# Kernel tuning notes

Measured on AMD Instinct MI355X. Metric: run time of the kernel, lower is better.

Reference implementation:

```python
import math
import jax
import jax.numpy as jnp
from jax import lax

D_MODEL = 1024
BATCH = 32
SEQ = 2048
DEPTH = 4

CHUNK = 64
N_BRANCH = 4
BRANCH_WIDTH = D_MODEL // N_BRANCH
RET_HEADS = 4
RET_DV = BRANCH_WIDTH // RET_HEADS
RET_DK = RET_DV // 2
ATT_HEADS = 4
ATT_DH = BRANCH_WIDTH // ATT_HEADS
ATT_LEFT_CHUNKS = 8
ATT_MAX_REL = 128
GLA_HEADS = 4
GLA_DV = BRANCH_WIDTH // GLA_HEADS
GLA_DK = GLA_DV // 2
GLA_GATE_RANK = 16
GLA_GATE_TAU = 16.0
S5_GROUP = 16
S5_GROUPS = BRANCH_WIDTH // S5_GROUP
S5_STATE = 64
D_FF = ((8 * D_MODEL // 3 + 255) // 256) * 256
DEEPNORM_ALPHA = (2.0 * DEPTH) ** 0.25
DEEPNORM_BETA = (8.0 * DEPTH) ** -0.25
LN_EPS = 1e-5
IN_SIZES = (
    RET_HEADS * RET_DK, RET_HEADS * RET_DK, RET_HEADS * RET_DV, RET_HEADS * RET_DV,
    ATT_HEADS * ATT_DH, ATT_HEADS * ATT_DH, ATT_HEADS * ATT_DH,
    GLA_HEADS * GLA_DK, GLA_HEADS * GLA_DK, GLA_HEADS * GLA_DV, GLA_HEADS * GLA_DV,
    GLA_GATE_RANK,
    BRANCH_WIDTH,
)
IN_WIDTH = sum(IN_SIZES)


def _split_cols(h, sizes):
    out, start = [], 0
    for s in sizes:
        out.append(h[..., start:start + s])
        start += s
    return out


def _layer_norm(x, g, b):
    xf = x.astype(jnp.float32)
    mu = jnp.mean(xf, axis=-1, keepdims=True)
    var = jnp.mean(jnp.square(xf - mu), axis=-1, keepdims=True)
    y = (xf - mu) * lax.rsqrt(var + LN_EPS) * g.astype(jnp.float32) + b.astype(jnp.float32)
    return y.astype(x.dtype)


def _head_norm(o):
    mu = jnp.mean(o, axis=-1, keepdims=True)
    var = jnp.mean(jnp.square(o - mu), axis=-1, keepdims=True)
    return (o - mu) * lax.rsqrt(var + LN_EPS)


def _rotary(x, pos):
    half = x.shape[-1] // 2
    inv = 1.0 / (10000.0 ** (jnp.arange(half, dtype=jnp.float32) / half))
    ang = pos.astype(jnp.float32)[:, None] * inv[None, :]
    cos = jnp.cos(ang)[None, :, None, :]
    sin = jnp.sin(ang)[None, :, None, :]
    x1, x2 = x[..., :half], x[..., half:]
    return jnp.concatenate([x1 * cos - x2 * sin, x1 * sin + x2 * cos], axis=-1)


def _retention(q, k, v, g):
    bsz, seq = q.shape[:2]
    nc = seq // CHUNK
    pos = jnp.arange(seq)
    qf = _rotary(q.astype(jnp.float32).reshape(bsz, seq, RET_HEADS, RET_DK), pos)
    kf = _rotary(k.astype(jnp.float32).reshape(bsz, seq, RET_HEADS, RET_DK), pos) * RET_DK ** -0.5
    vf = v.astype(jnp.float32)
    log_g = jnp.log(1.0 - 2.0 ** (-5.0 - jnp.arange(RET_HEADS, dtype=jnp.float32)))
    j = jnp.arange(CHUNK, dtype=jnp.float32)
    d_intra = jnp.exp(log_g[:, None, None] * jnp.abs(j[:, None] - j[None, :]))
    xi = jnp.exp(log_g[None, :] * (j[:, None] + 1.0))
    zeta = jnp.exp(log_g[None, :] * (CHUNK - 1.0 - j[:, None]))
    decay_chunk = jnp.exp(log_g * CHUNK)
    qc = qf.reshape(bsz, nc, CHUNK, RET_HEADS, RET_DK)
    kc = kf.reshape(bsz, nc, CHUNK, RET_HEADS, RET_DK)
    vc = vf.reshape(bsz, nc, CHUNK, RET_HEADS, RET_DV)
    s = jnp.einsum('bnqhd,bnkhd->bnhqk', qc, kc) * d_intra
    o_intra = jnp.einsum('bnhqk,bnkhe->bnqhe', s, vc)
    upd = jnp.einsum('bnkhd,bnkhe->bnhde', kc * zeta[None, None, :, :, None], vc)

    def step(state, u):
        return decay_chunk[None, :, None, None] * state + u, state

    init = jnp.zeros((bsz, RET_HEADS, RET_DK, RET_DV), jnp.float32)
    _, r_prev = lax.scan(step, init, jnp.moveaxis(upd, 1, 0))
    r_prev = jnp.moveaxis(r_prev, 0, 1)
    o_cross = jnp.einsum('bnqhd,bnhde->bnqhe', qc * xi[None, None, :, :, None], r_prev)
    o = _head_norm(o_intra + o_cross).reshape(bsz, seq, RET_HEADS * RET_DV)
    return (jax.nn.silu(g.astype(jnp.float32)) * o).astype(q.dtype)


def _chunk_attention(q, k, v, rel_bias):
    bsz, seq = q.shape[:2]
    nc = seq // CHUNK
    left = ATT_LEFT_CHUNKS * CHUNK
    band = left + CHUNK
    qf = q.astype(jnp.float32).reshape(bsz, seq, ATT_HEADS, ATT_DH) * ATT_DH ** -0.5
    kp = jnp.pad(k.astype(jnp.float32).reshape(bsz, seq, ATT_HEADS, ATT_DH), ((0, 0), (left, 0), (0, 0), (0, 0)))
    vp = jnp.pad(v.astype(jnp.float32).reshape(bsz, seq, ATT_HEADS, ATT_DH), ((0, 0), (left, 0), (0, 0), (0, 0)))
    jq = jnp.arange(CHUNK)[:, None]
    pk = jnp.arange(band)[None, :]
    rel = jnp.clip(left + jq - pk, -ATT_MAX_REL, ATT_MAX_REL) + ATT_MAX_REL
    bias = rel_bias.astype(jnp.float32)[:, rel]

    def one_chunk(i):
        start = i * CHUNK
        qi = lax.dynamic_slice_in_dim(qf, start, CHUNK, axis=1)
        ki = lax.dynamic_slice_in_dim(kp, start, band, axis=1)
        vi = lax.dynamic_slice_in_dim(vp, start, band, axis=1)
        s = jnp.einsum('bqhd,bkhd->bhqk', qi, ki) + bias[None]
        valid = (start - left + jnp.arange(band)) >= 0
        s = jnp.where(valid[None, None, None, :], s, -1e30)
        p = jax.nn.softmax(s, axis=-1)
        return jnp.einsum('bhqk,bkhd->bqhd', p, vi)

    o = lax.map(one_chunk, jnp.arange(nc))
    return jnp.moveaxis(o, 0, 1).reshape(bsz, seq, ATT_HEADS * ATT_DH).astype(q.dtype)


def _gla(q, k, v, r, a_lr, w_a_up, b_a):
    bsz, seq = q.shape[:2]
    nc = seq // CHUNK
    shp_k = (bsz, nc, CHUNK, GLA_HEADS, GLA_DK)
    qc = q.astype(jnp.float32).reshape(shp_k) * GLA_DK ** -0.5
    kc = k.astype(jnp.float32).reshape(shp_k)
    vc = v.astype(jnp.float32).reshape(bsz, nc, CHUNK, GLA_HEADS, GLA_DV)
    z = a_lr.astype(jnp.float32) @ w_a_up.astype(jnp.float32) + b_a.astype(jnp.float32)
    log_a = (jax.nn.log_sigmoid(z) / GLA_GATE_TAU).reshape(shp_k)
    cum = jnp.cumsum(log_a, axis=2)
    last = cum[:, :, -1:]
    k_dec = kc * jnp.exp(last - cum)
    upd = jnp.einsum('bnchk,bnchv->bnhkv', k_dec, vc)
    g_chunk = jnp.exp(last[:, :, 0])

    def combine(a, b):
        ga, ua = a
        gb, ub = b
        return ga * gb, gb[..., None] * ua + ub

    _, states = lax.associative_scan(combine, (g_chunk, upd), axis=1)
    o = jnp.einsum('bnchk,bnhkv->bnchv', qc, states)
    o = _head_norm(o).reshape(bsz, seq, GLA_HEADS * GLA_DV)
    return (jax.nn.silu(r.astype(jnp.float32)) * o).astype(q.dtype)


def _s5(u, lam_re, lam_im, log_dt, b_re, b_im, c_re, c_im, d_skip, w_glu, b_glu):
    bsz, seq = u.shape[:2]
    f32 = jnp.float32
    uf = u.astype(f32).reshape(bsz, seq, S5_GROUPS, S5_GROUP)
    lr, li = lam_re.astype(f32), lam_im.astype(f32)
    dt = jnp.exp(log_dt.astype(f32))[:, None]
    mag = jnp.exp(lr * dt)
    ab_re, ab_im = mag * jnp.cos(li * dt), mag * jnp.sin(li * dt)
    den = lr * lr + li * li
    nr, ni = ab_re - 1.0, ab_im
    coef_re = (nr * lr + ni * li) / den
    coef_im = (ni * lr - nr * li) / den
    br, bi = b_re.astype(f32), b_im.astype(f32)
    bb_re = coef_re[..., None] * br - coef_im[..., None] * bi
    bb_im = coef_re[..., None] * bi + coef_im[..., None] * br
    bu_re = jnp.einsum('bsgi,gpi->bsgp', uf, bb_re)
    bu_im = jnp.einsum('bsgi,gpi->bsgp', uf, bb_im)
    a_re = jnp.broadcast_to(ab_re, bu_re.shape)
    a_im = jnp.broadcast_to(ab_im, bu_im.shape)

    def combine(e1, e2):
        a1r, a1i, b1r, b1i = e1
        a2r, a2i, b2r, b2i = e2
        return (a2r * a1r - a2i * a1i, a2r * a1i + a2i * a1r,
                a2r * b1r - a2i * b1i + b2r, a2r * b1i + a2i * b1r + b2i)

    _, _, xr, xim = lax.associative_scan(combine, (a_re, a_im, bu_re, bu_im), axis=1)
    y = jnp.einsum('gip,bsgp->bsgi', c_re.astype(f32), xr) - jnp.einsum('gip,bsgp->bsgi', c_im.astype(f32), xim)
    y = y.reshape(bsz, seq, BRANCH_WIDTH) + d_skip.astype(f32) * uf.reshape(bsz, seq, BRANCH_WIDTH)
    y = jax.nn.gelu(y)
    y = y * jax.nn.sigmoid(y @ w_glu.astype(f32) + b_glu.astype(f32))
    return y.astype(u.dtype)


def setup_inputs(seed: int = 0) -> dict:
    key = jax.random.key(seed)
    ks = jax.random.split(key, 28)
    f32 = jnp.float32

    def nrm(k, shape, scale):
        return jax.random.normal(k, shape, f32) * scale

    n_idx = jnp.arange(S5_STATE, dtype=f32)
    gp = (DEPTH, S5_GROUPS, S5_STATE)
    return {
        'x': nrm(ks[0], (BATCH, SEQ, D_MODEL), 1.0),
        'w_in': nrm(ks[1], (DEPTH, D_MODEL, IN_WIDTH), D_MODEL ** -0.5),
        'gla_w_a': nrm(ks[2], (DEPTH, GLA_GATE_RANK, GLA_HEADS * GLA_DK), GLA_GATE_RANK ** -0.5),
        'gla_b_a': nrm(ks[3], (DEPTH, GLA_HEADS * GLA_DK), 0.1),
        'att_rel_bias': nrm(ks[4], (DEPTH, ATT_HEADS, 2 * ATT_MAX_REL + 1), 0.1),
        's5_lambda_re': -0.5 + nrm(ks[5], gp, 0.01),
        's5_lambda_im': math.pi * n_idx + nrm(ks[6], gp, 0.01),
        's5_log_dt': jax.random.uniform(ks[7], (DEPTH, S5_GROUPS), f32, math.log(1e-3), math.log(1e-1)),
        's5_b_re': nrm(ks[8], (DEPTH, S5_GROUPS, S5_STATE, S5_GROUP), (2.0 * S5_GROUP) ** -0.5),
        's5_b_im': nrm(ks[9], (DEPTH, S5_GROUPS, S5_STATE, S5_GROUP), (2.0 * S5_GROUP) ** -0.5),
        's5_c_re': nrm(ks[10], (DEPTH, S5_GROUPS, S5_GROUP, S5_STATE), S5_STATE ** -0.5),
        's5_c_im': nrm(ks[11], (DEPTH, S5_GROUPS, S5_GROUP, S5_STATE), S5_STATE ** -0.5),
        's5_d': nrm(ks[12], (DEPTH, BRANCH_WIDTH), 1.0),
        's5_w_glu': nrm(ks[13], (DEPTH, BRANCH_WIDTH, BRANCH_WIDTH), BRANCH_WIDTH ** -0.5),
        's5_b_glu': nrm(ks[14], (DEPTH, BRANCH_WIDTH), 0.02),
        'w_gate': nrm(ks[15], (DEPTH, N_BRANCH, D_MODEL, D_MODEL), D_MODEL ** -0.5),
        'b_gate': nrm(ks[16], (DEPTH, N_BRANCH, D_MODEL), 0.02),
        'w_branch': nrm(ks[17], (DEPTH, N_BRANCH, BRANCH_WIDTH, D_MODEL), BRANCH_WIDTH ** -0.5),
        'w_out': nrm(ks[18], (DEPTH, D_MODEL, D_MODEL), D_MODEL ** -0.5 * DEEPNORM_BETA),
        'ln1_g': 1.0 + nrm(ks[19], (DEPTH, D_MODEL), 0.02),
        'ln1_b': nrm(ks[20], (DEPTH, D_MODEL), 0.02),
        'w_ffn_gate': nrm(ks[21], (DEPTH, D_MODEL, D_FF), D_MODEL ** -0.5),
        'w_ffn_up': nrm(ks[22], (DEPTH, D_MODEL, D_FF), D_MODEL ** -0.5),
        'w_ffn_down': nrm(ks[23], (DEPTH, D_FF, D_MODEL), D_FF ** -0.5 * DEEPNORM_BETA),
        'ln2_g': 1.0 + nrm(ks[24], (DEPTH, D_MODEL), 0.02),
        'ln2_b': nrm(ks[25], (DEPTH, D_MODEL), 0.02),
    }


def reference(x, w_in, gla_w_a, gla_b_a, att_rel_bias, s5_lambda_re, s5_lambda_im, s5_log_dt,
              s5_b_re, s5_b_im, s5_c_re, s5_c_im, s5_d, s5_w_glu, s5_b_glu, w_gate, b_gate,
              w_branch, w_out, ln1_g, ln1_b, w_ffn_gate, w_ffn_up, w_ffn_down, ln2_g, ln2_b):
# ... rest of the reference not shown
```

## Files before the change

kernel.hip:

```cpp
#include <hip/hip_runtime.h>
#include <hip/hip_cooperative_groups.h>
#include <cstdint>
#include <cstdio>
namespace cg = cooperative_groups;

#define LAS __attribute__((address_space(3)))
typedef unsigned short bf16_t;
typedef short bf16x8 __attribute__((ext_vector_type(8)));
typedef float f32x4 __attribute__((ext_vector_type(4)));
typedef float f32x2 __attribute__((ext_vector_type(2)));
typedef unsigned u32x4 __attribute__((ext_vector_type(4)));
typedef unsigned u32x2 __attribute__((ext_vector_type(2)));

constexpr int M = 65536, DM = 1024, SEQ = 2048, NCH = 32;
constexpr int NH = 2320;
constexpr int NINP = 2816;
constexpr int DFF = 2816;
constexpr int S5K = 1152;
constexpr float ALPHA = 1.681792830507429f;
constexpr float LN_EPS = 1e-5f;
constexpr int C_RQ = 0, C_RK = 128, C_RV = 256, C_RG = 512, C_AQ = 768, C_AK = 1024, C_AV = 1280, C_GQ = 1536, C_GK = 1664, C_GV = 1792, C_GR = 2048, C_GA = 2304, C_SU = 2320;

constexpr size_t MiB = 1u << 20;
constexpr size_t WS_ROT = 1 * MiB;
// ... 9 lines not shown
constexpr size_t WS_WT = 48 * MiB;
constexpr size_t WS_XB = 88 * MiB;
constexpr size_t WS_O = 216 * MiB;
constexpr size_t WS_E = 344 * MiB;
constexpr size_t WS_U2 = 636 * MiB;
constexpr size_t WS_RU = 676 * MiB;
constexpr size_t WS_GU = 708 * MiB;
constexpr size_t WS_GL = 740 * MiB;
constexpr size_t WS_ES = 741 * MiB;
constexpr size_t WS_YS = 749 * MiB;
constexpr int LDS_BYTES = 147456;

struct Params { const float* in[26]; float* out; unsigned char* ws; };
typedef const __attribute__((address_space(4))) Params* CPP;

__device__ __forceinline__ float bflo(unsigned w) { return __uint_as_float(w << 16); }
__device__ __forceinline__ float bfhi(unsigned w) { return __uint_as_float(w & 0xffff0000u); }
__device__ __forceinline__ float bf2f(bf16_t b) { return __uint_as_float((unsigned)b << 16); }
__device__ __forceinline__ unsigned f2bf(float f) { unsigned u = __float_as_uint(f); return (u + 0x7fffu + ((u >> 16) & 1u)) >> 16; }
__device__ __forceinline__ unsigned pk2(float lo, float hi) { return f2bf(lo) | (f2bf(hi) << 16); }
__device__ __forceinline__ unsigned cvt_pk_bf16(float lo, float hi) { unsigned r; asm volatile("v_cvt_pk_bf16_f32 %0, %1, %2" : "=v"(r) : "v"(lo), "v"(hi)); return r; }
__device__ __forceinline__ float sigm(float x) { return __builtin_amdgcn_rcpf(1.0f + __expf(-x)); }
__device__ __forceinline__ float silu_f(float x) { return x * sigm(x); }
__device__ __forceinline__ float gelu_tanh(float v) { return v * sigm(1.5957691216057308f * (v + 0.044715f * v * v * v)); }
__device__ __forceinline__ void unpack8(u32x4 w, float* o) {
    o[0] = bflo(w.x); o[1] = bfhi(w.x); o[2] = bflo(w.y); o[3] = bfhi(w.y); o[4] = bflo(w.z); o[5] = bfhi(w.z); o[6] = bflo(w.w); o[7] = bfhi(w.w);
}
__device__ __forceinline__ u32x4 pack8(const float* v) { u32x4 w; w.x = pk2(v[0], v[1]); w.y = pk2(v[2], v[3]); w.z = pk2(v[4], v[5]); w.w = pk2(v[6], v[7]); return w; }
__device__ __forceinline__ int otid() { int t = threadIdx.x; asm volatile("" : "+v"(t)); return t; }
__device__ __forceinline__ int obid() { int b = blockIdx.x; asm volatile("" : "+s"(b)); return b; }
__device__ __forceinline__ int ogrid() { int b = gridDim.x; asm volatile("" : "+s"(b)); return b; }
__device__ __forceinline__ float wave_sum(float v) {
#pragma unroll
    for (int o = 1; o < 64; o <<= 1) v += __shfl_xor(v, o);
    return v;
}
// ... 9 lines not shown

struct Sched {
    int nM, nN, nwg, G, c, mode;
    __device__ __forceinline__ bool next(int i, Unit& u) const {
        const long L = (long)i * G + c; if (L >= nwg) return false;
        if (mode == 2) { u.pm = (int)L; u.pn = (int)(L >> 2); u.ak = 0; return true; }
        if (mode == 3) { const int g = (int)(L >> 4); u.pm = 4 * g + (int)((L >> 2) & 3); u.pn = 4 * g + (int)(L & 3); u.ak = 0; return true; }
        int wgid = (int)L; { const int q = nwg / NXCD, r = nwg % NXCD, xcd = wgid % NXCD, off = wgid / NXCD; wgid = (xcd < r ? xcd * (q + 1) : r * (q + 1) + (xcd - r) * q) + off; }
        const int nig = WGM * nN, gid = wgid / nig, fm = gid * WGM, gsz = (nM - fm) < WGM ? (nM - fm) : WGM;
        u.pm = fm + ((wgid % nig) % gsz); u.pn = (wgid % nig) / gsz; u.ak = (mode == 1) ? (u.pn >> 2) * 256 : 0; return true;
    }
};

struct Epi {
    int mode; bool perm;
    unsigned char* ws; const float* dskip; const float* bglu; const float* bgate; const float* xres; float* xout;
    __device__ __forceinline__ void operator()(const f32x4 (&acc)[2][2][4][2], const Unit& u, int wr, int wc, int fr, int fq) const {
        const int row0 = u.pm * BM + wr * 64 + fr;
        bf16_t* const H = (bf16_t*)(ws + WS_E); bf16_t* const U2 = (bf16_t*)(ws + WS_U2); float* const ES = (float*)(ws + WS_ES); bf16_t* const YS = (bf16_t*)(ws + WS_YS);
        bf16_t* const Ob = (bf16_t*)(ws + WS_O); bf16_t* const P = (bf16_t*)(ws + WS_E); bf16_t* const MIX = (bf16_t*)(ws + WS_O); bf16_t* const HF = (bf16_t*)(ws + WS_E);
        if (mode == 0) {
#pragma unroll
            for (int ai = 0; ai < 2; ++ai)
#pragma unroll
                for (int m = 0; m < 4; ++m) { const int r = row0 + ai * HALF + m * 16;
#pragma unroll
                    for (int bj = 0; bj < 2; ++bj) { const int c0 = u.pn * BM + bj * HALF + wc * 32 + 8 * fq;
                        const f32x4 v0 = acc[ai][bj][m][0], v1 = acc[ai][bj][m][1];
                        u32x4 w; w.x = cvt_pk_bf16(v0[0], v0[1]); w.y = cvt_pk_bf16(v0[2], v0[3]); w.z = cvt_pk_bf16(v1[0], v1[1]); w.w = cvt_pk_bf16(v1[2], v1[3]);
                        if (c0 < C_SU) *(u32x4*)(H + (size_t)r * NH + c0) = w;
                        else if (c0 < C_SU + 256) { const int c = c0 - C_SU, g = c >> 4, ci = c & 15;
// ... 50 lines not shown
#pragma unroll
            for (int b = 0; b < 4; ++b) bv[b] = *(const f32x4*)(bgate + b * 1024 + ch0);
#pragma unroll
            for (int ai = 0; ai < 2; ++ai)
#pragma unroll
                for (int m = 0; m < 4; ++m) { const int r = row0 + ai * HALF + m * 16; f32x4 mix = (f32x4){0.f, 0.f, 0.f, 0.f};
#pragma unroll
                    for (int bj = 0; bj < 2; ++bj)
#pragma unroll
                        for (int n = 0; n < 2; ++n) { const int b = 2 * bj + n; const f32x4 a = acc[ai][bj][m][n] + bv[b];
                            const u32x2 pw = *(const u32x2*)(P + (size_t)r * 4096 + b * 1024 + ch0);
                            mix[0] += sigm(a[0]) * bflo(pw.x); mix[1] += sigm(a[1]) * bfhi(pw.x); mix[2] += sigm(a[2]) * bflo(pw.y); mix[3] += sigm(a[3]) * bfhi(pw.y); }
                    u32x2 w; w.x = cvt_pk_bf16(mix[0], mix[1]); w.y = cvt_pk_bf16(mix[2], mix[3]);
                    *(u32x2*)(MIX + (size_t)r * DM + ch0) = w; }
        } else if (mode == 6) {
#pragma unroll
            for (int ai = 0; ai < 2; ++ai)
#pragma unroll
                for (int m = 0; m < 4; ++m) { const int r = row0 + ai * HALF + m * 16;
#pragma unroll
                    for (int bj = 0; bj < 2; ++bj)
#pragma unroll
                        for (int n = 0; n < 2; ++n) { const int c = u.pn * BM + bj * HALF + wc * 32 + n * 16 + 4 * fq;
                            const f32x4 xr = *(const f32x4*)(xres + (size_t)r * DM + c);
                            *(f32x4*)(xout + (size_t)r * DM + c) = xr * ALPHA + acc[ai][bj][m][n]; } }
        } else {
#pragma unroll
            for (int ai = 0; ai < 2; ++ai)
#pragma unroll
                for (int m = 0; m < 4; ++m) { const int r = row0 + ai * HALF + m * 16;
#pragma unroll
                    for (int bj = 0; bj < 2; ++bj) { const int ch0 = 128 * u.pn + 64 * bj + 16 * wc + 4 * fq;
                        const f32x4 gt = acc[ai][bj][m][0], up = acc[ai][bj][m][1];
                        u32x2 w; w.x = cvt_pk_bf16(silu_f(gt[0]) * up[0], silu_f(gt[1]) * up[1]); w.y = cvt_pk_bf16(silu_f(gt[2]) * up[2], silu_f(gt[3]) * up[3]);
                        *(u32x2*)(HF + (size_t)r * DFF + ch0) = w; } }
        }
    }
};

__device__ __forceinline__ void gemm_phase(LAS unsigned char* lds, const Gemm g, const Sched& S, const Epi& E) {
// ... 3 lines not shown
#pragma unroll
    for (int i = 0; i < 2; ++i) { int R, C; stage_rc(tid * 16 + i * 8192, R, C); const int Rb = E.perm ? ((R & ~31) + perm32(R & 31)) : R;
        voffA[i] = (unsigned)(R * g.lda + C) * 2u; voffB[i] = (unsigned)(Rb * g.ldb + C) * 2u; }
    const size_t kstep = (size_t)(BK * 2);
    const size_t hstepA = (size_t)HALF * g.lda * 2, hstepB = (size_t)HALF * g.ldb * 2;
    const size_t tstepA = 2 * hstepA, tstepB = 2 * hstepB;
    const unsigned ldsw = (unsigned)wid * 1024u;
    const int aoff = lds_byte(wr * 64 + fr, fq * 8), boff = lds_byte(wc * 32 + fr, fq * 8);
#define PG8_SA(b, h) (((b) * 2 + (h)) * HTB)
#define PG8_SB(b, h) ((4 + (b) * 2 + (h)) * HTB)
#define PG8_STAGE(bufoff, gbase, voff) do { _Pragma("unroll") for (int _i = 0; _i < 2; ++_i) \
        __builtin_amdgcn_global_load_lds((const unsigned*)((const char*)(gbase) + (voff)[_i]), (LAS unsigned*)(lds + (bufoff) + ldsw + _i * 8192), 16, 0, 0); } while (0)
#define PG8_LDA(dst, b, h) do { _Pragma("unroll") for (int m = 0; m < 4; ++m) _Pragma("unroll") for (int k = 0; k < 2; ++k) dst[m][k] = *(const LAS bf16x8*)(lds + PG8_SA(b, h) + aoff + m * 2048 + k * 1024); } while (0)
#define PG8_LDB(dst, b, h) do { _Pragma("unroll") for (int n = 0; n < 2; ++n) _Pragma("unroll") for (int k = 0; k < 2; ++k) dst[n][k] = *(const LAS bf16x8*)(lds + PG8_SB(b, h) + boff + n * 2048 + k * 1024); } while (0)
#define PG8_MMA(ai, bj, At, Bt) do { __builtin_amdgcn_s_setprio(1); _Pragma("unroll") for (int m = 0; m < 4; ++m) _Pragma("unroll") for (int n = 0; n < 2; ++n) _Pragma("unroll") for (int k = 0; k < 2; ++k) \
        acc[ai][bj][m][n] = __builtin_amdgcn_mfma_f32_16x16x32_bf16(Bt[n][k], At[m][k], acc[ai][bj][m][n], 0, 0, 0); __builtin_amdgcn_s_setprio(0); } while (0)
#define PG8_WAIT_V(n) asm volatile("s_waitcnt vmcnt(" #n ")" ::: "memory")
#define PG8_WAIT_L(n) asm volatile("s_waitcnt lgkmcnt(" #n ")" ::: "memory")
#define PG8_BAR __builtin_amdgcn_s_barrier()
#define PG8_SCHED __builtin_amdgcn_sched_barrier(0)
    Unit cur, nxt; int ui = 0;
    if (!S.next(0, cur)) return;
    f32x4 acc[2][2][4][2];
#pragma unroll
    for (int a = 0; a < 2; ++a)
#pragma unroll
        for (int b = 0; b < 2; ++b)
#pragma unroll
            for (int m = 0; m < 4; ++m)
#pragma unroll
                for (int n = 0; n < 2; ++n) acc[a][b][m][n] = (f32x4){0.f, 0.f, 0.f, 0.f};
// ... 143 lines not shown
    for (int e = gt; e < 16 * 1024 * 64; e += NT) { const int s = e & 63, row = (e >> 6) & 1023, g = e >> 16; const int j = row >> 4, i = row & 15;
        u32x4 w0 = (u32x4){0u, 0u, 0u, 0u}, w1 = w0;
        if (s <= j) { const float* k = KN + ((size_t)(g * 64 + (j - s)) * 16 + i) * 16; float v[16];
#pragma unroll
            for (int c = 0; c < 16; c += 4) { const f32x4 t = *(const f32x4*)(k + c); v[c] = t[0]; v[c + 1] = t[1]; v[c + 2] = t[2]; v[c + 3] = t[3]; }
            w0 = pack8(v); w1 = pack8(v + 8); }
        bf16_t* d = WT + ((size_t)(g * 1024 + row)) * S5K + s * 16; *(u32x4*)d = w0; *(u32x4*)(d + 8) = w1; }
    for (int e = gt; e < 16 * 1024 * 64; e += NT) { const int pp = e & 63, row = (e >> 6) & 1023, g = e >> 16; const int j = row >> 4, i = row & 15; const int gp = (l * 16 + g) * 64 + pp;
        const float lr = p->in[5][gp], li = p->in[6][gp], dt = expf(p->in[7][l * 16 + g]);
        float ar, ai2; s5_abar_pow(lr, li, dt, j + 1, ar, ai2);
        const size_t gi = ((size_t)(l * 16 + g) * 16 + i) * 64 + pp; const float c_r = p->in[10][gi], c_i = p->in[11][gi];
        bf16_t* d = WT + ((size_t)(g * 1024 + row)) * S5K + 1024 + pp;
        d[0] = (bf16_t)f2bf(c_r * ar - c_i * ai2); d[64] = (bf16_t)f2bf(-(c_r * ai2 + c_i * ar)); }
}

__device__ __forceinline__ void ln_pass(float* x, bf16_t* xb, const float* gam, const float* bet) {
    const int lane = otid() & 63, gw = obid() * 8 + (otid() >> 6), NGW = ogrid() * 8;
    f32x4 gv[4], bv[4];
#pragma unroll
    for (int j = 0; j < 4; ++j) { gv[j] = *((const f32x4*)gam + lane + 64 * j); bv[j] = *((const f32x4*)bet + lane + 64 * j); }
    for (int m = gw; m < M; m += NGW) {
        f32x4* xr = (f32x4*)(x + (size_t)m * DM) + lane;
        f32x4 v[4]; float s = 0.f;
#pragma unroll
        for (int j = 0; j < 4; ++j) { v[j] = xr[64 * j]; s += (v[j].x + v[j].y) + (v[j].z + v[j].w); }
        const float mean = wave_sum(s) * (1.f / DM); float s2 = 0.f;
#pragma unroll
        for (int j = 0; j < 4; ++j) { v[j] = v[j] - mean; s2 += (v[j].x * v[j].x + v[j].y * v[j].y) + (v[j].z * v[j].z + v[j].w * v[j].w); }
        const float rstd = 1.f / sqrtf(wave_sum(s2) * (1.f / DM) + LN_EPS);
        u32x2* o8 = (u32x2*)(xb + (size_t)m * DM) + lane;
#pragma unroll
        for (int j = 0; j < 4; ++j) { const f32x4 y = v[j] * rstd * gv[j] + bv[j]; xr[64 * j] = y; u32x2 w; w.x = pk2(y.x, y.y); w.y = pk2(y.z, y.w); o8[64 * j] = w; }
    }
}

__device__ __forceinline__ void load_tile64(const bf16_t* src, int pitch, LAS float* dst, int dpitch, float scale, int tid) {
    const int idx = tid * 8, r = idx >> 6, c = idx & 63;
    const u32x4 w = *(const u32x4*)(src + (size_t)r * pitch + c); float f[8]; unpack8(w, f);
#pragma unroll
    for (int e = 0; e < 8; ++e) dst[r * dpitch + c + e] = f[e] * scale;
}

__device__ __forceinline__ void attn_items(CPP p, int l, LAS unsigned char* lds) {
    LAS float* Qs = (LAS float*)lds; LAS float* Ks = Qs + 64 * 68; LAS float* Vs = Ks + 64 * 68; LAS float* Ps = Vs + 64 * 68; LAS float* bs = Ps + 64 * 65;
    const bf16_t* H = (const bf16_t*)(p->ws + WS_E); bf16_t* O = (bf16_t*)(p->ws + WS_O);
    const int tid = otid(), row = tid >> 3, sub = tid & 7;
    for (int it = obid(); it < 4096; it += ogrid()) {
// ... 80 lines not shown
        float mx = -1e30f, ls = 0.f;
        int cb = 0;
        for (int kc = kc0; kc <= i; ++kc) {
            const bool more = kc < i;
            asm volatile("s_waitcnt vmcnt(0)" ::: "memory");
#pragma unroll
            for (int c = 0; c < 8; ++c) kr[c] = kn[c];
            if (more) { const size_t tk = t0 - (size_t)(i - kc - 1) * 64;
#pragma unroll
                for (int t = 0; t < 4; ++t) { kn[t] = *(const u32x4*)(H + (tk + r32) * NH + C_AK + h * 64 + 16 * t + 8 * hi); kn[4 + t] = *(const u32x4*)(H + (tk + 32 + r32) * NH + C_AK + h * 64 + 16 * t + 8 * hi); }
                ATT_VDMA(tk, cb ^ 1); }
            f32x16 p0, p1;
#pragma unroll
            for (int v = 0; v < 16; ++v) { p0[v] = 0.f; p1[v] = 0.f; }
#pragma unroll
            for (int t = 0; t < 4; ++t) { p0 = __builtin_amdgcn_mfma_f32_32x32x16_bf16(__builtin_bit_cast(bf16x8, kr[t]), qf[t], p0, 0, 0, 0);
                p1 = __builtin_amdgcn_mfma_f32_32x32x16_bf16(__builtin_bit_cast(bf16x8, kr[4 + t]), qf[t], p1, 0, 0, 0); }
            const int dl = i - kc;
            if (dl >= 3) {
#pragma unroll
                for (int v = 0; v < 16; ++v) { p0[v] += bfar; p1[v] += bfar; }
            } else { const int base = dl * 64 + qh * 32 + r32 - 4 * hi + 128;
#pragma unroll
                for (int v = 0; v < 16; ++v) { const int kv = (v & 3) + 8 * (v >> 2); int d0 = base - kv, d1 = base - kv - 32; d0 = d0 > 256 ? 256 : d0; d1 = d1 > 256 ? 256 : d1;
                    p0[v] += bs[d0]; p1[v] += bs[d1]; } }
            float cm = fmaxf(p0[0], p1[0]);
#pragma unroll
            for (int v = 1; v < 16; ++v) cm = fmaxf(cm, fmaxf(p0[v], p1[v]));
            cm = fmaxf(cm, __shfl_xor(cm, 32));
            const float mn = fmaxf(mx, cm), al = __expf(mx - mn); mx = mn;
            float ps = 0.f;
#pragma unroll
            for (int v = 0; v < 16; ++v) { p0[v] = __expf(p0[v] - mn); p1[v] = __expf(p1[v] - mn); ps += p0[v] + p1[v]; }
            ls = ls * al + ps;
#pragma unroll
            for (int v = 0; v < 16; ++v) { o0[v] *= al; o1[v] *= al; }
            bf16x8 pb[4];
            { u32x4 w; w.x = cvt_pk_bf16(p0[0], p0[1]); w.y = cvt_pk_bf16(p0[2], p0[3]); w.z = cvt_pk_bf16(p0[4], p0[5]); w.w = cvt_pk_bf16(p0[6], p0[7]); pb[0] = __builtin_bit_cast(bf16x8, w);
              w.x = cvt_pk_bf16(p0[8], p0[9]); w.y = cvt_pk_bf16(p0[10], p0[11]); w.z = cvt_pk_bf16(p0[12], p0[13]); w.w = cvt_pk_bf16(p0[14], p0[15]); pb[1] = __builtin_bit_cast(bf16x8, w);
              w.x = cvt_pk_bf16(p1[0], p1[1]); w.y = cvt_pk_bf16(p1[2], p1[3]); w.z = cvt_pk_bf16(p1[4], p1[5]); w.w = cvt_pk_bf16(p1[6], p1[7]); pb[2] = __builtin_bit_cast(bf16x8, w);
              w.x = cvt_pk_bf16(p1[8], p1[9]); w.y = cvt_pk_bf16(p1[10], p1[11]); w.z = cvt_pk_bf16(p1[12], p1[13]); w.w = cvt_pk_bf16(p1[14], p1[15]); pb[3] = __builtin_bit_cast(bf16x8, w); }
            const LAS unsigned char* vb = Vl + cb * 8192 + (4 * hi + ((lane & 15) >> 2)) * 128 + ((lane >> 4) & 1) * 32 + (lane & 3) * 8;
#pragma unroll
            for (int ks = 0; ks < 4; ++ks) {
#pragma unroll
                for (int dh = 0; dh < 2; ++dh) { const s16x4 lo = lds_tr16(vb + ks * 2048 + dh * 64), hh = lds_tr16(vb + ks * 2048 + 1024 + dh * 64);
                    const bf16x8 va = (bf16x8){lo[0], lo[1], lo[2], lo[3], hh[0], hh[1], hh[2], hh[3]};
                    if (dh == 0) o0 = __builtin_amdgcn_mfma_f32_32x32x16_bf16(va, pb[ks], o0, 0, 0, 0); else o1 = __builtin_amdgcn_mfma_f32_32x32x16_bf16(va, pb[ks], o1, 0, 0, 0); } }
            cb ^= 1;
        }
        ls += __shfl_xor(ls, 32);
        const float inv = 1.f / ls;
        asm volatile("s_waitcnt lgkmcnt(0)" ::: "memory");
#pragma unroll
        for (int v = 0; v < 16; ++v) { const int d = (v & 3) + 8 * (v >> 2) + 4 * hi;
            *(LAS bf16_t*)(stg + r32 * 144 + d * 2) = (bf16_t)f2bf(o0[v] * inv); *(LAS bf16_t*)(stg + r32 * 144 + (32 + d) * 2) = (bf16_t)f2bf(o1[v] * inv); }
        asm volatile("s_waitcnt lgkmcnt(0)" ::: "memory");
#pragma unroll
        for (int c = 0; c < 4; ++c) { const int row = c * 8 + (lane >> 3), ch = lane & 7; const u32x4 w = *(const LAS u32x4*)(stg + row * 144 + ch * 16);
            *(u32x4*)(O + (t0 + qh * 32 + row) * DM + 256 + h * 64 + ch * 8) = w; }
    }
#undef ATT_VDMA
}
// ... 46 lines not shown
            __syncthreads();
        }
        const int dk = tid >> 4, dv0 = (tid & 15) * 4; f32x4 a = (f32x4){0.f, 0.f, 0.f, 0.f};
#pragma unroll 8
        for (int j = 0; j < 64; ++j) { const float kk = kt[j * 33 + dk]; const f32x4 v4 = *(const LAS f32x4*)(vv + j * 68 + dv0); a += v4 * kk; }
        float* dst = (gla ? GU : RU) + (size_t)(bi * 4 + h) * 2048 + dk * 64 + dv0;
        *(f32x4*)dst = a;
    }
}

__device__ __forceinline__ void scan_items(CPP p, int l) {
    float* RU = (float*)(p->ws + WS_RU); float* GU = (float*)(p->ws + WS_GU); const float* GL = (const float*)(p->ws + WS_GL);
    const float* ES = (const float*)(p->ws + WS_ES); bf16_t* U2 = (bf16_t*)(p->ws + WS_U2);
    const int gt = obid() * 512 + otid(), NT = ogrid() * 512;
    for (int e = gt; e < 262144; e += NT) { const int dvk = e & 2047, bh = e >> 11, h = bh & 3, b = bh >> 2;
        const float dec = expf(64.f * ret_logg(h)); float st = 0.f;
        for (int i = 0; i < 32; ++i) { const size_t idx = (size_t)((b * 32 + i) * 4 + h) * 2048 + dvk; const float t = RU[idx]; RU[idx] = st; st = st * dec + t; } }
    for (int e = gt; e < 262144; e += NT) { const int dvk = e & 2047, bh = e >> 11, h = bh & 3, b = bh >> 2; float st = 0.f;
        for (int i = 0; i < 32; ++i) { const size_t bih = (size_t)((b * 32 + i) * 4 + h); const float gl = GL[bih * 32 + (dvk >> 6)];
            st = __expf(gl) * st + GU[bih * 2048 + dvk]; GU[bih * 2048 + dvk] = st; } }
    for (int e = gt; e < 32768; e += NT) { const int pp = e & 63, g = (e >> 6) & 15, b = e >> 10; const int gp = (l * 16 + g) * 64 + pp;
        const float lr = p->in[5][gp], li = p->in[6][gp], dt = expf(p->in[7][l * 16 + g]);
        float ar, ai2; s5_abar_pow(lr, li, dt, 64, ar, ai2);
        float xr = 0.f, xi = 0.f;
        for (int i = 0; i < 32; ++i) { const size_t row = (size_t)g * 1024 + b * 32 + i;
            U2[row * S5K + 1024 + pp] = (bf16_t)f2bf(xr); U2[row * S5K + 1088 + pp] = (bf16_t)f2bf(xi);
            const float er = ES[row * 128 + pp], ei = ES[row * 128 + 64 + pp];
            const float nr = ar * xr - ai2 * xi + er, ni = ar * xi + ai2 * xr + ei; xr = nr; xi = ni; } }
}

__device__ __forceinline__ void out_items(CPP p, int l, LAS unsigned char* lds) {
    LAS float* qt = (LAS float*)lds; LAS float* kt = qt + 64 * 33; LAS float* vv = kt + 64 * 33; LAS float* Sm = vv + 64 * 68; LAS float* Rm = Sm + 64 * 65;
    const bf16_t* H = (const bf16_t*)(p->ws + WS_E); const float* rot = (const float*)(p->ws + WS_ROT); bf16_t* O = (bf16_t*)(p->ws + WS_O);
    const float* RU = (const float*)(p->ws + WS_RU); const float* GU = (const float*)(p->ws + WS_GU);
    const int tid = otid();
    for (int it = obid(); it < 8192; it += ogrid()) {
        const int gla = it >> 12, h = it & 3, bi = (it >> 2) & 1023, i = bi & 31;
        const size_t t0 = (size_t)bi * 64;
        const int n = tid >> 3, dv0 = (tid & 7) * 8;
        float acc[8];
#pragma unroll
        for (int e = 0; e < 8; ++e) acc[e] = 0.f;
        __syncthreads();
// ... 125 lines not shown
    { const float* x = p->in[0]; const int gt = obid() * 512 + otid(), NT = ogrid() * 512;
        for (size_t e = gt; e < (size_t)M * DM / 8; e += NT) { const f32x4 a = *((const f32x4*)x + 2 * e), b = *((const f32x4*)x + 2 * e + 1);
            u32x4 w; w.x = pk2(a[0], a[1]); w.y = pk2(a[2], a[3]); w.z = pk2(b[0], b[1]); w.w = pk2(b[2], b[3]); *((u32x4*)XB + e) = w; } }
    grid.sync();
    convert_weights(p, 0, lds);
    xcd_barrier(bar);

    for (int l = 0; l < 4; ++l) {
        for (int s = 0; s < 12; ++s) {
            p = (CPP)__builtin_amdgcn_kernarg_segment_ptr(); asm volatile("" : "+s"(p));
            pg8::Gemm g; pg8::Sched S; pg8::Epi E;
            bool do_gemm = true;
            S.G = ogrid(); S.c = obid(); S.mode = 0; S.nM = M / 256; S.nN = 1;
            E.mode = 0; E.perm = true;
            E.ws = ws; E.dskip = p->in[12] + l * 256; E.bglu = p->in[14] + l * 256; E.bgate = p->in[16] + (size_t)l * 4096;
            E.xres = p->out; E.xout = p->out;
            g.A = XB; g.Bt = (const bf16_t*)(ws + WS_WIN); g.lda = DM; g.ldb = DM; g.K = DM;
            switch (s) {
                case 0: S.nN = NINP / 256; E.mode = 0; E.perm = true; break;
                case 1: g.A = (const bf16_t*)(ws + WS_U2); g.Bt = (const bf16_t*)(ws + WS_WE); g.lda = S5K; g.ldb = 1024; g.K = 1024; S.mode = 2; S.nM = 64; S.nN = 1; E.mode = 1; break;
                case 3: g.A = (const bf16_t*)(ws + WS_U2); g.Bt = (const bf16_t*)(ws + WS_WT); g.lda = S5K; g.ldb = S5K; g.K = S5K; S.mode = 3; S.nM = 64; S.nN = 4; E.mode = 2; break;
                case 4: g.A = (const bf16_t*)(ws + WS_YS); g.Bt = (const bf16_t*)(ws + WS_WGLU); g.lda = 256; g.ldb = 256; g.K = 256; S.nN = 1; E.mode = 3; break;
                case 5: g.A = (const bf16_t*)(ws + WS_O); g.Bt = (const bf16_t*)(ws + WS_WB); g.lda = DM; g.ldb = 256; g.K = 256; S.mode = 1; S.nN = 16; E.mode = 4; break;
                case 6: g.Bt = (const bf16_t*)(ws + WS_WG); S.nN = 16; E.mode = 5; E.perm = false; break;
                case 7: g.A = (const bf16_t*)(ws + WS_O); g.Bt = (const bf16_t*)(ws + WS_WO); S.nN = 4; E.mode = 6; E.perm = false; E.xres = (l == 0) ? p->in[0] : p->out; break;
                case 9: g.Bt = (const bf16_t*)(ws + WS_WFF); S.nN = 22; E.mode = 7; E.perm = false; break;
                case 10: g.A = (const bf16_t*)(ws + WS_E); g.Bt = (const bf16_t*)(ws + WS_WD); g.lda = DFF; g.ldb = DFF; g.K = DFF; S.nN = 4; E.mode = 6; E.perm = false; break;
                default: do_gemm = false; break;
            }
            S.nwg = S.nM * S.nN;
            if (do_gemm) pg8::gemm_phase(lds, g, S, E);
            if (s == 1) { attn_mfma(p, l, lds); upd_items(p, l, lds); }
            else if (s == 2) scan_items(p, l);
            else if (s == 3) out_items(p, l, lds);
            else if (s == 8) { ln_pass(p->out, XB, p->in[19] + l * DM, p->in[20] + l * DM); if (l < 3) s5_tables(p, l + 1, lds); }
            else if (s == 11) { ln_pass(p->out, XB, p->in[24] + l * DM, p->in[25] + l * DM); if (l < 3) convert_weights(p, l + 1, lds); }
            xcd_barrier(bar);
        }
    }
}

extern "C" void kernel_launch(void* const* d_in, const int* in_sizes, int n_in, void* d_out, int out_size, void* d_ws, size_t ws_size, hipStream_t stream) {
    static int grid_blocks = 0;
    if (!grid_blocks) {
        int dev = 0, cus = 0;
        hipGetDevice(&dev);
        hipDeviceGetAttribute(&cus, hipDeviceAttributeMultiprocessorCount, dev);
        hipFuncSetAttribute((const void*)mega, hipFuncAttributeMaxDynamicSharedMemorySize, LDS_BYTES);
        grid_blocks = cus > 0 ? cus : 256;
    }
    (void)hipMemsetAsync(d_ws, 0, 65536, stream);
// ... 8 lines not shown
```

Measured before the change: 14.70 ms.

## Switch storage to fp16, keep residual stream in half precision, unroll scans

```diff
diff --git a/kernel.hip b/kernel.hip
--- a/kernel.hip
+++ b/kernel.hip
@@ -47,12 +47,14 @@
 struct Params { const float* in[26]; float* out; unsigned char* ws; };
 typedef const __attribute__((address_space(4))) Params* CPP;
 
-__device__ __forceinline__ float bflo(unsigned w) { return __uint_as_float(w << 16); }
-__device__ __forceinline__ float bfhi(unsigned w) { return __uint_as_float(w & 0xffff0000u); }
-__device__ __forceinline__ float bf2f(bf16_t b) { return __uint_as_float((unsigned)b << 16); }
-__device__ __forceinline__ unsigned f2bf(float f) { unsigned u = __float_as_uint(f); return (u + 0x7fffu + ((u >> 16) & 1u)) >> 16; }
-__device__ __forceinline__ unsigned pk2(float lo, float hi) { return f2bf(lo) | (f2bf(hi) << 16); }
-__device__ __forceinline__ unsigned cvt_pk_bf16(float lo, float hi) { unsigned r; asm volatile("v_cvt_pk_bf16_f32 %0, %1, %2" : "=v"(r) : "v"(lo), "v"(hi)); return r; }
+typedef _Float16 half2_t __attribute__((ext_vector_type(2)));
+typedef _Float16 half8_t __attribute__((ext_vector_type(8)));
+__device__ __forceinline__ float bflo(unsigned w) { return (float)__builtin_bit_cast(half2_t, w)[0]; }
+__device__ __forceinline__ float bfhi(unsigned w) { return (float)__builtin_bit_cast(half2_t, w)[1]; }
+__device__ __forceinline__ float bf2f(bf16_t b) { return (float)__builtin_bit_cast(_Float16, b); }
+__device__ __forceinline__ unsigned f2bf(float f) { return (unsigned)__builtin_bit_cast(unsigned short, (_Float16)f); }
+__device__ __forceinline__ unsigned pk2(float lo, float hi) { const half2_t v = {(_Float16)lo, (_Float16)hi}; return __builtin_bit_cast(unsigned, v); }
+__device__ __forceinline__ unsigned cvt_pk_bf16(float lo, float hi) { return pk2(lo, hi); }
 __device__ __forceinline__ float sigm(float x) { return __builtin_amdgcn_rcpf(1.0f + __expf(-x)); }
 __device__ __forceinline__ float silu_f(float x) { return x * sigm(x); }
 __device__ __forceinline__ float gelu_tanh(float v) { return v * sigm(1.5957691216057308f * (v + 0.044715f * v * v * v)); }
@@ -92,7 +94,7 @@
 
 struct Epi {
     int mode; bool perm;
-    unsigned char* ws; const float* dskip; const float* bglu; const float* bgate; const float* xres; float* xout;
+    unsigned char* ws; const float* dskip; const float* bglu; const float* bgate;
     __device__ __forceinline__ void operator()(const f32x4 (&acc)[2][2][4][2], const Unit& u, int wr, int wc, int fr, int fq) const {
         const int row0 = u.pm * BM + wr * 64 + fr;
         bf16_t* const H = (bf16_t*)(ws + WS_E); bf16_t* const U2 = (bf16_t*)(ws + WS_U2); float* const ES = (float*)(ws + WS_ES); bf16_t* const YS = (bf16_t*)(ws + WS_YS);
@@ -173,6 +175,7 @@
                     u32x2 w; w.x = cvt_pk_bf16(mix[0], mix[1]); w.y = cvt_pk_bf16(mix[2], mix[3]);
                     *(u32x2*)(MIX + (size_t)r * DM + ch0) = w; }
         } else if (mode == 6) {
+            bf16_t* const XBp = (bf16_t*)(ws + WS_XB);
 #pragma unroll
             for (int ai = 0; ai < 2; ++ai)
 #pragma unroll
@@ -181,8 +184,9 @@
                     for (int bj = 0; bj < 2; ++bj)
 #pragma unroll
                         for (int n = 0; n < 2; ++n) { const int c = u.pn * BM + bj * HALF + wc * 32 + n * 16 + 4 * fq;
-                            const f32x4 xr = *(const f32x4*)(xres + (size_t)r * DM + c);
-                            *(f32x4*)(xout + (size_t)r * DM + c) = xr * ALPHA + acc[ai][bj][m][n]; } }
+                            u32x2* px = (u32x2*)(XBp + (size_t)r * DM + c); const u32x2 xw = *px; const f32x4 a = acc[ai][bj][m][n];
+                            u32x2 w; w.x = cvt_pk_bf16(bflo(xw.x) * ALPHA + a[0], bfhi(xw.x) * ALPHA + a[1]); w.y = cvt_pk_bf16(bflo(xw.y) * ALPHA + a[2], bfhi(xw.y) * ALPHA + a[3]);
+                            *px = w; } }
         } else {
 #pragma unroll
             for (int ai = 0; ai < 2; ++ai)
@@ -216,7 +220,7 @@
 #define PG8_LDA(dst, b, h) do { _Pragma("unroll") for (int m = 0; m < 4; ++m) _Pragma("unroll") for (int k = 0; k < 2; ++k) dst[m][k] = *(const LAS bf16x8*)(lds + PG8_SA(b, h) + aoff + m * 2048 + k * 1024); } while (0)
 #define PG8_LDB(dst, b, h) do { _Pragma("unroll") for (int n = 0; n < 2; ++n) _Pragma("unroll") for (int k = 0; k < 2; ++k) dst[n][k] = *(const LAS bf16x8*)(lds + PG8_SB(b, h) + boff + n * 2048 + k * 1024); } while (0)
 #define PG8_MMA(ai, bj, At, Bt) do { __builtin_amdgcn_s_setprio(1); _Pragma("unroll") for (int m = 0; m < 4; ++m) _Pragma("unroll") for (int n = 0; n < 2; ++n) _Pragma("unroll") for (int k = 0; k < 2; ++k) \
-        acc[ai][bj][m][n] = __builtin_amdgcn_mfma_f32_16x16x32_bf16(Bt[n][k], At[m][k], acc[ai][bj][m][n], 0, 0, 0); __builtin_amdgcn_s_setprio(0); } while (0)
+        acc[ai][bj][m][n] = __builtin_amdgcn_mfma_f32_16x16x32_f16(__builtin_bit_cast(half8_t, Bt[n][k]), __builtin_bit_cast(half8_t, At[m][k]), acc[ai][bj][m][n], 0, 0, 0); __builtin_amdgcn_s_setprio(0); } while (0)
 #define PG8_WAIT_V(n) asm volatile("s_waitcnt vmcnt(" #n ")" ::: "memory")
 #define PG8_WAIT_L(n) asm volatile("s_waitcnt lgkmcnt(" #n ")" ::: "memory")
 #define PG8_BAR __builtin_amdgcn_s_barrier()
@@ -390,23 +394,38 @@
         d[0] = (bf16_t)f2bf(c_r * ar - c_i * ai2); d[64] = (bf16_t)f2bf(-(c_r * ai2 + c_i * ar)); }
 }
 
-__device__ __forceinline__ void ln_pass(float* x, bf16_t* xb, const float* gam, const float* bet) {
+__device__ __forceinline__ void ln_pass(bf16_t* xb, float* fout, const float* gam, const float* bet) {
     const int lane = otid() & 63, gw = obid() * 8 + (otid() >> 6), NGW = ogrid() * 8;
     f32x4 gv[4], bv[4];
 #pragma unroll
-    for (int j = 0; j < 4; ++j) { gv[j] = *((const f32x4*)gam + lane + 64 * j); bv[j] = *((const f32x4*)bet + lane + 64 * j); }
-    for (int m = gw; m < M; m += NGW) {
-        f32x4* xr = (f32x4*)(x + (size_t)m * DM) + lane;
-        f32x4 v[4]; float s = 0.f;
-#pragma unroll
-        for (int j = 0; j < 4; ++j) { v[j] = xr[64 * j]; s += (v[j].x + v[j].y) + (v[j].z + v[j].w); }
-        const float mean = wave_sum(s) * (1.f / DM); float s2 = 0.f;
-#pragma unroll
-        for (int j = 0; j < 4; ++j) { v[j] = v[j] - mean; s2 += (v[j].x * v[j].x + v[j].y * v[j].y) + (v[j].z * v[j].z + v[j].w * v[j].w); }
-        const float rstd = 1.f / sqrtf(wave_sum(s2) * (1.f / DM) + LN_EPS);
-        u32x2* o8 = (u32x2*)(xb + (size_t)m * DM) + lane;
-#pragma unroll
-        for (int j = 0; j < 4; ++j) { const f32x4 y = v[j] * rstd * gv[j] + bv[j]; xr[64 * j] = y; u32x2 w; w.x = pk2(y.x, y.y); w.y = pk2(y.z, y.w); o8[64 * j] = w; }
+    for (int j = 0; j < 2; ++j) { gv[2 * j] = *(const f32x4*)(gam + 512 * j + lane * 8); gv[2 * j + 1] = *(const f32x4*)(gam + 512 * j + lane * 8 + 4);
+        bv[2 * j] = *(const f32x4*)(bet + 512 * j + lane * 8); bv[2 * j + 1] = *(const f32x4*)(bet + 512 * j + lane * 8 + 4); }
+    for (int m0 = gw * 2; m0 < M; m0 += NGW * 2) {
+        u32x4 w[2][2];
+#pragma unroll
+        for (int rr = 0; rr < 2; ++rr)
+#pragma unroll
+            for (int j = 0; j < 2; ++j) w[rr][j] = *(const u32x4*)(xb + (size_t)(m0 + rr) * DM + 512 * j + lane * 8);
+#pragma unroll
+        for (int rr = 0; rr < 2; ++rr) {
+            float v[16]; unpack8(w[rr][0], v); unpack8(w[rr][1], v + 8);
+            float s = 0.f;
+#pragma unroll
+            for (int e = 0; e < 16; ++e) s += v[e];
+            const float mean = wave_sum(s) * (1.f / DM); float s2 = 0.f;
+#pragma unroll
+            for (int e = 0; e < 16; ++e) { v[e] -= mean; s2 += v[e] * v[e]; }
+            const float rstd = 1.f / sqrtf(wave_sum(s2) * (1.f / DM) + LN_EPS);
+#pragma unroll
+            for (int j = 0; j < 2; ++j) {
+#pragma unroll
+                for (int q = 0; q < 2; ++q)
+#pragma unroll
+                    for (int e = 0; e < 4; ++e) v[8 * j + 4 * q + e] = v[8 * j + 4 * q + e] * rstd * gv[2 * j + q][e] + bv[2 * j + q][e];
+                *(u32x4*)(xb + (size_t)(m0 + rr) * DM + 512 * j + lane * 8) = pack8(v + 8 * j);
+                if (fout) { *(f32x4*)(fout + (size_t)(m0 + rr) * DM + 512 * j + lane * 8) = (f32x4){v[8 * j], v[8 * j + 1], v[8 * j + 2], v[8 * j + 3]};
+                    *(f32x4*)(fout + (size_t)(m0 + rr) * DM + 512 * j + lane * 8 + 4) = (f32x4){v[8 * j + 4], v[8 * j + 5], v[8 * j + 6], v[8 * j + 7]}; } }
+        }
     }
 }
 
@@ -517,8 +536,8 @@
 #pragma unroll
             for (int v = 0; v < 16; ++v) { p0[v] = 0.f; p1[v] = 0.f; }
 #pragma unroll
-            for (int t = 0; t < 4; ++t) { p0 = __builtin_amdgcn_mfma_f32_32x32x16_bf16(__builtin_bit_cast(bf16x8, kr[t]), qf[t], p0, 0, 0, 0);
-                p1 = __builtin_amdgcn_mfma_f32_32x32x16_bf16(__builtin_bit_cast(bf16x8, kr[4 + t]), qf[t], p1, 0, 0, 0); }
+            for (int t = 0; t < 4; ++t) { p0 = __builtin_amdgcn_mfma_f32_32x32x16_f16(__builtin_bit_cast(half8_t, kr[t]), __builtin_bit_cast(half8_t, qf[t]), p0, 0, 0, 0);
+                p1 = __builtin_amdgcn_mfma_f32_32x32x16_f16(__builtin_bit_cast(half8_t, kr[4 + t]), __builtin_bit_cast(half8_t, qf[t]), p1, 0, 0, 0); }
             const int dl = i - kc;
             if (dl >= 3) {
 #pragma unroll
@@ -549,7 +568,7 @@
 #pragma unroll
                 for (int dh = 0; dh < 2; ++dh) { const s16x4 lo = lds_tr16(vb + ks * 2048 + dh * 64), hh = lds_tr16(vb + ks * 2048 + 1024 + dh * 64);
                     const bf16x8 va = (bf16x8){lo[0], lo[1], lo[2], lo[3], hh[0], hh[1], hh[2], hh[3]};
-                    if (dh == 0) o0 = __builtin_amdgcn_mfma_f32_32x32x16_bf16(va, pb[ks], o0, 0, 0, 0); else o1 = __builtin_amdgcn_mfma_f32_32x32x16_bf16(va, pb[ks], o1, 0, 0, 0); } }
+                    if (dh == 0) o0 = __builtin_amdgcn_mfma_f32_32x32x16_f16(__builtin_bit_cast(half8_t, va), __builtin_bit_cast(half8_t, pb[ks]), o0, 0, 0, 0); else o1 = __builtin_amdgcn_mfma_f32_32x32x16_f16(__builtin_bit_cast(half8_t, va), __builtin_bit_cast(half8_t, pb[ks]), o1, 0, 0, 0); } }
             cb ^= 1;
         }
         ls += __shfl_xor(ls, 32);
@@ -626,19 +645,28 @@
     const float* ES = (const float*)(p->ws + WS_ES); bf16_t* U2 = (bf16_t*)(p->ws + WS_U2);
     const int gt = obid() * 512 + otid(), NT = ogrid() * 512;
     for (int e = gt; e < 262144; e += NT) { const int dvk = e & 2047, bh = e >> 11, h = bh & 3, b = bh >> 2;
-        const float dec = expf(64.f * ret_logg(h)); float st = 0.f;
-        for (int i = 0; i < 32; ++i) { const size_t idx = (size_t)((b * 32 + i) * 4 + h) * 2048 + dvk; const float t = RU[idx]; RU[idx] = st; st = st * dec + t; } }
-    for (int e = gt; e < 262144; e += NT) { const int dvk = e & 2047, bh = e >> 11, h = bh & 3, b = bh >> 2; float st = 0.f;
-        for (int i = 0; i < 32; ++i) { const size_t bih = (size_t)((b * 32 + i) * 4 + h); const float gl = GL[bih * 32 + (dvk >> 6)];
-            st = __expf(gl) * st + GU[bih * 2048 + dvk]; GU[bih * 2048 + dvk] = st; } }
+        const float dec = expf(64.f * ret_logg(h)); float st = 0.f; float t[32];
+        float* base = RU + (size_t)(b * 32 * 4 + h) * 2048 + dvk;
+#pragma unroll
+        for (int i = 0; i < 32; ++i) t[i] = base[(size_t)i * 8192];
+#pragma unroll
+        for (int i = 0; i < 32; ++i) { base[(size_t)i * 8192] = st; st = st * dec + t[i]; } }
+    for (int e = gt; e < 262144; e += NT) { const int dvk = e & 2047, bh = e >> 11, h = bh & 3, b = bh >> 2; float st = 0.f; float t[32], gl[32];
+        float* base = GU + (size_t)(b * 32 * 4 + h) * 2048 + dvk; const float* gb = GL + (size_t)(b * 32 * 4 + h) * 32 + (dvk >> 6);
+#pragma unroll
+        for (int i = 0; i < 32; ++i) { t[i] = base[(size_t)i * 8192]; gl[i] = gb[i * 128]; }
+#pragma unroll
+        for (int i = 0; i < 32; ++i) { st = __expf(gl[i]) * st + t[i]; base[(size_t)i * 8192] = st; } }
     for (int e = gt; e < 32768; e += NT) { const int pp = e & 63, g = (e >> 6) & 15, b = e >> 10; const int gp = (l * 16 + g) * 64 + pp;
         const float lr = p->in[5][gp], li = p->in[6][gp], dt = expf(p->in[7][l * 16 + g]);
         float ar, ai2; s5_abar_pow(lr, li, dt, 64, ar, ai2);
-        float xr = 0.f, xi = 0.f;
-        for (int i = 0; i < 32; ++i) { const size_t row = (size_t)g * 1024 + b * 32 + i;
-            U2[row * S5K + 1024 + pp] = (bf16_t)f2bf(xr); U2[row * S5K + 1088 + pp] = (bf16_t)f2bf(xi);
-            const float er = ES[row * 128 + pp], ei = ES[row * 128 + 64 + pp];
-            const float nr = ar * xr - ai2 * xi + er, ni = ar * xi + ai2 * xr + ei; xr = nr; xi = ni; } }
+        float xr = 0.f, xi = 0.f; float er[32], ei[32];
+        const size_t row0 = (size_t)g * 1024 + b * 32;
+#pragma unroll
+        for (int i = 0; i < 32; ++i) { er[i] = ES[(row0 + i) * 128 + pp]; ei[i] = ES[(row0 + i) * 128 + 64 + pp]; }
+#pragma unroll
+        for (int i = 0; i < 32; ++i) { U2[(row0 + i) * S5K + 1024 + pp] = (bf16_t)f2bf(xr); U2[(row0 + i) * S5K + 1088 + pp] = (bf16_t)f2bf(xi);
+            const float nr = ar * xr - ai2 * xi + er[i], ni = ar * xi + ai2 * xr + ei[i]; xr = nr; xi = ni; } }
 }
 
 __device__ __forceinline__ void out_items(CPP p, int l, LAS unsigned char* lds) {
@@ -794,7 +822,6 @@
             S.G = ogrid(); S.c = obid(); S.mode = 0; S.nM = M / 256; S.nN = 1;
             E.mode = 0; E.perm = true;
             E.ws = ws; E.dskip = p->in[12] + l * 256; E.bglu = p->in[14] + l * 256; E.bgate = p->in[16] + (size_t)l * 4096;
-            E.xres = p->out; E.xout = p->out;
             g.A = XB; g.Bt = (const bf16_t*)(ws + WS_WIN); g.lda = DM; g.ldb = DM; g.K = DM;
             switch (s) {
                 case 0: S.nN = NINP / 256; E.mode = 0; E.perm = true; break;
@@ -803,7 +830,7 @@
                 case 4: g.A = (const bf16_t*)(ws + WS_YS); g.Bt = (const bf16_t*)(ws + WS_WGLU); g.lda = 256; g.ldb = 256; g.K = 256; S.nN = 1; E.mode = 3; break;
                 case 5: g.A = (const bf16_t*)(ws + WS_O); g.Bt = (const bf16_t*)(ws + WS_WB); g.lda = DM; g.ldb = 256; g.K = 256; S.mode = 1; S.nN = 16; E.mode = 4; break;
                 case 6: g.Bt = (const bf16_t*)(ws + WS_WG); S.nN = 16; E.mode = 5; E.perm = false; break;
-                case 7: g.A = (const bf16_t*)(ws + WS_O); g.Bt = (const bf16_t*)(ws + WS_WO); S.nN = 4; E.mode = 6; E.perm = false; E.xres = (l == 0) ? p->in[0] : p->out; break;
+                case 7: g.A = (const bf16_t*)(ws + WS_O); g.Bt = (const bf16_t*)(ws + WS_WO); S.nN = 4; E.mode = 6; E.perm = false; break;
                 case 9: g.Bt = (const bf16_t*)(ws + WS_WFF); S.nN = 22; E.mode = 7; E.perm = false; break;
                 case 10: g.A = (const bf16_t*)(ws + WS_E); g.Bt = (const bf16_t*)(ws + WS_WD); g.lda = DFF; g.ldb = DFF; g.K = DFF; S.nN = 4; E.mode = 6; E.perm = false; break;
                 default: do_gemm = false; break;
@@ -813,8 +840,8 @@
             if (s == 1) { attn_mfma(p, l, lds); upd_items(p, l, lds); }
             else if (s == 2) scan_items(p, l);
             else if (s == 3) out_items(p, l, lds);
-            else if (s == 8) { ln_pass(p->out, XB, p->in[19] + l * DM, p->in[20] + l * DM); if (l < 3) s5_tables(p, l + 1, lds); }
-            else if (s == 11) { ln_pass(p->out, XB, p->in[24] + l * DM, p->in[25] + l * DM); if (l < 3) convert_weights(p, l + 1, lds); }
+            else if (s == 8) { ln_pass(XB, nullptr, p->in[19] + l * DM, p->in[20] + l * DM); if (l < 3) s5_tables(p, l + 1, lds); }
+            else if (s == 11) { ln_pass(XB, (l == 3) ? p->out : nullptr, p->in[24] + l * DM, p->in[25] + l * DM); if (l < 3) convert_weights(p, l + 1, lds); }
             xcd_barrier(bar);
         }
     }
```

New measurement: 13.85 ms. 1.06x faster.
